# Kernel tuning notes

Measured on AMD Instinct MI355X. Metric: run time of the kernel, lower is better.

Reference implementation:

```python
import jax, jax.numpy as jnp
from jax import lax
import numpy as np

D_MODEL = 1024
BATCH = 16
SEQ = 256
DEPTH = 2
DEC_BATCH = 4
DEC_SEQ = 1024

F32 = jnp.float32
GRID_W = 64
N_MIXERS = 4
W_GRP = D_MODEL // N_MIXERS
N_HEADS = 4
HEAD_V = W_GRP // N_HEADS
HGRN_DK = HEAD_V
GLA_DK = HEAD_V // 2
GLA_RANK = 16
GLA_NORMALIZER = 16.0
RG_BLOCKS = N_HEADS
RG_BLOCK = W_GRP // RG_BLOCKS
RG_CONV = 4
RG_C = 8.0
SCONV_W = 3
D_FF = 4 * D_MODEL
CHUNK = 32
EPS = 1e-6
F_FLOOR = 1e-20
SPLIT_SIZES = (
    N_HEADS * HGRN_DK, N_HEADS * HEAD_V, N_HEADS * HGRN_DK, N_HEADS * HGRN_DK, W_GRP,
    N_HEADS * GLA_DK, N_HEADS * GLA_DK, W_GRP, W_GRP, GLA_RANK, GLA_RANK,
    W_GRP, W_GRP,
    W_GRP, W_GRP, W_GRP,
)
PROJ_W = sum(SPLIT_SIZES)


def rmsnorm(x, g):
    xf = x.astype(F32)
    y = xf * lax.rsqrt(jnp.mean(xf * xf, axis=-1, keepdims=True) + EPS)
    return (y * g.astype(F32)).astype(x.dtype)


def to_heads(t):
    b, l, _ = t.shape
    return t.reshape(b, l, N_HEADS, -1).transpose(0, 2, 1, 3)


def head_norm_gate(o, g, gain):
    b, h, l, dv = o.shape
    o = o.transpose(0, 2, 1, 3)
    o = o * lax.rsqrt(jnp.mean(o * o, axis=-1, keepdims=True) + EPS)
    o = o.reshape(b, l, h * dv) * gain.astype(F32)
    return (o * jax.nn.silu(g.astype(F32))).astype(g.dtype)


def chunk_gla(q, k, v, log_a, s0):
    b, h, l, dk = q.shape
    dv = v.shape[-1]
    n = l // CHUNK
    q = q.reshape(b, h, n, CHUNK, dk)
    k = k.reshape(b, h, n, CHUNK, dk)
    v = v.reshape(b, h, n, CHUNK, dv)
    cum = jnp.cumsum(log_a.reshape(b, h, n, CHUNK, dk), axis=3)
    last = cum[:, :, :, -1:, :]
    causal = jnp.tril(jnp.ones((CHUNK, CHUNK), dtype=bool))[:, :, None]
    diff = cum[:, :, :, :, None, :] - cum[:, :, :, None, :, :]
    decay = jnp.where(causal, jnp.exp(jnp.minimum(diff, 0.0)), 0.0)
    scores = jnp.einsum('bhntd,bhnsd,bhntsd->bhnts', q, k, decay)
    o_intra = jnp.einsum('bhnts,bhnse->bhnte', scores, v)
    ds = jnp.einsum('bhncd,bhnce->bhnde', k * jnp.exp(last - cum), v)
    a_chunk = jnp.exp(last[:, :, :, 0, :])

    def step(s, inp):
        a_n, ds_n = inp
        return a_n[..., None] * s + ds_n, s

    s_final, s_in = lax.scan(step, s0, (jnp.moveaxis(a_chunk, 2, 0), jnp.moveaxis(ds, 2, 0)))
    s_in = jnp.moveaxis(s_in, 0, 2)
    o_inter = jnp.einsum('bhntd,bhnde->bhnte', q * jnp.exp(cum), s_in)
    return (o_intra + o_inter).reshape(b, h, l, dv), s_final


def bidirectional_gla(q, v, ks, log_as, s0):
    outs, finals = [], []
    for d in range(2):
        qd, kd, vd, ad = q, ks[d], v, log_as[d]
        if d == 1:
            qd, kd, vd, ad = (jnp.flip(t, axis=2) for t in (qd, kd, vd, ad))
        o, sf = chunk_gla(qd, kd, vd, ad, s0[:, d].astype(F32))
        outs.append(jnp.flip(o, axis=2) if d == 1 else o)
        finals.append(sf)
    return outs[0] + outs[1], jnp.stack(finals, axis=1)


def hgrn2_mixer(q, i, f_fwd, f_bwd, g, lb, norm_g, s0):
    qh = to_heads(q.astype(F32))
    vh = to_heads(i.astype(F32))
    lb = lb.astype(F32)
    ks, las = [], []
    for d, fl in enumerate((f_fwd, f_bwd)):
        f = lb[d] + (1.0 - lb[d]) * jax.nn.sigmoid(fl.astype(F32))
        log_f = jnp.log(jnp.maximum(f, F_FLOOR))
        ks.append(to_heads(1.0 - f))
        las.append(to_heads(log_f))
    o, sf = bidirectional_gla(qh, vh, ks, las, s0)
    return head_norm_gate(o, g, norm_g), sf


def gla_mixer(q, k, v, g, a_fwd, a_bwd, wa2, ba2, norm_g, s0):
    qh = to_heads(q.astype(F32)) * (GLA_DK ** -0.5)
    kh = to_heads(k.astype(F32))
    vh = to_heads(v.astype(F32))
    las = [to_heads(jax.nn.log_sigmoid((a @ wa2[d] + ba2[d]).astype(F32)) / GLA_NORMALIZER)
           for d, a in enumerate((a_fwd, a_bwd))]
    o, sf = bidirectional_gla(qh, vh, [kh, kh], las, s0)
    return head_norm_gate(o, g, norm_g), sf


def causal_conv(u, w, bias):
    l = u.shape[1]
    kw = w.shape[0]
    up = jnp.pad(u, ((0, 0), (kw - 1, 0), (0, 0)))
    out = bias
    for j in range(kw):
        out = out + up[:, j:j + l] * w[j]
    return out


def block_diag(x, w, bias):
    b, l, _ = x.shape
    y = jnp.einsum('blnc,ncd->blnd', x.reshape(b, l, RG_BLOCKS, RG_BLOCK), w.astype(F32))
    return y.reshape(b, l, W_GRP) + bias.astype(F32)


def rglru_scan(x, r, ig, lam, h0):
    log_a = -RG_C * r * jax.nn.softplus(-lam)
    a = jnp.exp(log_a)
    bx = jnp.sqrt(-jnp.expm1(2.0 * log_a)) * (ig * x)
    bx = bx.at[:, 0].add(a[:, 0] * h0)

    def combine(e1, e2):
        a1, b1 = e1
        a2, b2 = e2
        return a1 * a2, a2 * b1 + b2

    _, h = lax.associative_scan(combine, (a, bx), axis=1)
    return h, h[:, -1]


def rglru_mixer(u, gate, conv_w, conv_b, w_r, b_r, w_i, b_i, lam, h0):
    u = u.astype(F32)
    outs, finals = [], []
    for d in range(2):
        ud = jnp.flip(u, axis=1) if d == 1 else u
        xc = causal_conv(ud, conv_w[d].astype(F32), conv_b[d].astype(F32))
        r = jax.nn.sigmoid(block_diag(xc, w_r[d], b_r[d]))
        ig = jax.nn.sigmoid(block_diag(xc, w_i[d], b_i[d]))
        h, hf = rglru_scan(xc, r, ig, lam[d].astype(F32), h0[:, d].astype(F32))
        outs.append(jnp.flip(h, axis=1) if d == 1 else h)
        finals.append(hf)
    y = (outs[0] + outs[1]) * jax.nn.gelu(gate.astype(F32))
    return y.astype(gate.dtype), jnp.stack(finals, axis=1)


def short_conv_mixer(bg, cg, v, w, rows):
    u = cg * v
    b, l, ch = u.shape
    u = u.reshape(b, rows, l // rows, ch)
    pad = SCONV_W // 2
    up = jnp.pad(u, ((0, 0), (0, 0), (pad, pad), (0, 0)))
    seg = l // rows
    y = up[:, :, 0:seg] * w[0]
    for j in range(1, SCONV_W):
        y = y + up[:, :, j:j + seg] * w[j]
    return bg * y.reshape(b, l, ch)


def trunk_layer(x, mod, rows, s_hgrn, s_gla, s_rg, lb, norm1_g, norm2_g, w_in, w_out,
                hgrn_norm_g, gla_wa2, gla_ba2, gla_norm_g, rg_conv_w, rg_conv_b,
                rg_w_r, rg_b_r, rg_w_i, rg_b_i, rg_lambda, sconv_w, mlp_w1, mlp_w2):
    shift1, scale1, gate1, shift2, scale2, gate2 = jnp.split(mod[:, None, :], 6, axis=-1)
    h = rmsnorm(x, norm1_g) * (1 + scale1) + shift1
    proj = h @ w_in
    points = np.cumsum(SPLIT_SIZES)[:-1].tolist()
    (a_q, a_i, a_ff, a_fb, a_g, b_q, b_k, b_v, b_g, b_af, b_ab,
     c_x, c_g, d_b, d_c, d_v) = jnp.split(proj, points, axis=-1)
    o_a, sf_a = hgrn2_mixer(a_q, a_i, a_ff, a_fb, a_g, lb, hgrn_norm_g, s_hgrn)
    o_b, sf_b = gla_mixer(b_q, b_k, b_v, b_g, b_af, b_ab, gla_wa2, gla_ba2, gla_norm_g, s_gla)
    o_c, sf_c = rglru_mixer(c_x, c_g, rg_conv_w, rg_conv_b, rg_w_r, rg_b_r, rg_w_i, rg_b_i,
                            rg_lambda, s_rg)
    o_d = short_conv_mixer(d_b, d_c, d_v, sconv_w, rows)
    mix = jnp.concatenate([o_a, o_b, o_c, o_d], axis=-1) @ w_out
    x = x + gate1 * mix
    h2 = rmsnorm(x, norm2_g) * (1 + scale2) + shift2
    ff = jnp.square(jax.nn.relu(h2 @ mlp_w1)) @ mlp_w2
    x = x + gate2 * ff
    return x, sf_a, sf_b, sf_c


def setup_inputs(seed: int = 0) -> dict:
    key = jax.random.key(seed)
    ks = jax.random.split(key, 32)
    D = D_MODEL

    def nrm(k, shape, s):
        return jax.random.normal(k, shape, F32) * s

    def gain(k, shape):
        return 1.0 + 0.1 * jax.random.normal(k, shape, F32)

    u = jax.random.uniform(ks[29], (DEPTH, 2, W_GRP), F32, 0.9, 0.999)
    p_a = u ** (1.0 / RG_C)
    rg_lambda = jnp.log(p_a) - jnp.log1p(-p_a)
    return {
        'x_prompt': nrm(ks[0], (BATCH, SEQ, D), 1.0),
        'x_sample': nrm(ks[1], (DEC_BATCH, DEC_SEQ, D), 1.0),
        'state_hgrn': nrm(ks[2], (DEC_BATCH, DEPTH, 2, N_HEADS, HGRN_DK, HEAD_V), 0.5),
        'state_gla': nrm(ks[3], (DEC_BATCH, DEPTH, 2, N_HEADS, GLA_DK, HEAD_V), 0.5),
        'state_rglru': nrm(ks[4], (DEC_BATCH, DEPTH, 2, W_GRP), 0.5),
        'c': nrm(ks[5], (DEC_BATCH, D), 1.0),
        'c_ctx': nrm(ks[6], (D,), 1.0),
        'norm1_g': gain(ks[7], (DEPTH, D)),
        'norm2_g': gain(ks[8], (DEPTH, D)),
        'ada_w': nrm(ks[9], (DEPTH, D, 6 * D), 0.3 * D ** -0.5),
        'ada_b': nrm(ks[10], (DEPTH, 6 * D), 0.02),
        'w_in': nrm(ks[11], (DEPTH, D, PROJ_W), D ** -0.5),
        'w_out': nrm(ks[12], (DEPTH, D, D), D ** -0.5),
        'hgrn_lb_logits': nrm(ks[13], (DEPTH, 2, W_GRP), 1.0),
        'hgrn_norm_g': gain(ks[14], (DEPTH, W_GRP)),
        'gla_wa2': nrm(ks[15], (DEPTH, 2, GLA_RANK, N_HEADS * GLA_DK), GLA_RANK ** -0.5),
        'gla_ba2': nrm(ks[16], (DEPTH, 2, N_HEADS * GLA_DK), 0.1),
        'gla_norm_g': gain(ks[17], (DEPTH, W_GRP)),
        'rg_conv_w': nrm(ks[18], (DEPTH, 2, RG_CONV, W_GRP), RG_CONV ** -0.5),
        'rg_conv_b': nrm(ks[19], (DEPTH, 2, W_GRP), 0.02),
        'rg_w_r': nrm(ks[20], (DEPTH, 2, RG_BLOCKS, RG_BLOCK, RG_BLOCK), RG_BLOCK ** -0.5),
        'rg_b_r': nrm(ks[21], (DEPTH, 2, W_GRP), 0.02),
        'rg_w_i': nrm(ks[22], (DEPTH, 2, RG_BLOCKS, RG_BLOCK, RG_BLOCK), RG_BLOCK ** -0.5),
        'rg_b_i': nrm(ks[23], (DEPTH, 2, W_GRP), 0.02),
        'rg_lambda': rg_lambda,
        'sconv_w': nrm(ks[24], (DEPTH, SCONV_W, W_GRP), SCONV_W ** -0.5),
        'mlp_w1': nrm(ks[25], (DEPTH, D, D_FF), D ** -0.5),
        'mlp_w2': nrm(ks[26], (DEPTH, D_FF, D), D_FF ** -0.5),
        'final_norm_g': gain(ks[27], (D,)),
    }


def reference(x_prompt, x_sample, state_hgrn, state_gla, state_rglru, c, c_ctx,
              norm1_g, norm2_g, ada_w, ada_b, w_in, w_out, hgrn_lb_logits, hgrn_norm_g,
              gla_wa2, gla_ba2, gla_norm_g, rg_conv_w, rg_conv_b, rg_w_r, rg_b_r,
              rg_w_i, rg_b_i, rg_lambda, sconv_w, mlp_w1, mlp_w2, final_norm_g):
    sm = jax.nn.softmax(hgrn_lb_logits.astype(F32), axis=0)
    lower_bounds = jnp.cumsum(sm, axis=0) - sm[0]
    b_ctx = x_prompt.shape[0]
    rows = x_sample.shape[1] // GRID_W
    zero_h = jnp.zeros((b_ctx, 2, N_HEADS, HGRN_DK, HEAD_V), F32)
    zero_g = jnp.zeros((b_ctx, 2, N_HEADS, GLA_DK, HEAD_V), F32)
    zero_r = jnp.zeros((b_ctx, 2, W_GRP), F32)
    xp, xs = x_prompt, x_sample
    new_h, new_g, new_r = [], [], []
    for l in range(DEPTH):
        lw = (norm1_g[l], norm2_g[l], w_in[l], w_out[l], hgrn_norm_g[l], gla_wa2[l], gla_ba2[l],
              gla_norm_g[l], rg_conv_w[l], rg_conv_b[l], rg_w_r[l], rg_b_r[l], rg_w_i[l],
# ... rest of the reference not shown
```

## Files before the change

### kernel.hip

```cpp
#include <hip/hip_runtime.h>
#include <hip/hip_cooperative_groups.h>
#include <cstdio>
#include <cstdint>
namespace cg = cooperative_groups;

#ifndef MEGA
#define MEGA 1
#endif
#ifndef REPEAT_MASK
#define REPEAT_MASK 0u
#endif

#define DI __device__ __forceinline__
#define LAS __attribute__((address_space(3)))
typedef unsigned short bf16_t;
typedef short bf16x8 __attribute__((ext_vector_type(8)));
typedef float f32x4 __attribute__((ext_vector_type(4)));
typedef float f32x16 __attribute__((ext_vector_type(16)));
typedef unsigned u32x4 __attribute__((ext_vector_type(4)));
typedef unsigned u32x2 __attribute__((ext_vector_type(2)));
typedef __bf16 bf16x2_t __attribute__((ext_vector_type(2)));
typedef float f32x2_t __attribute__((ext_vector_type(2)));

constexpr int NTOK = 8192, DM = 1024, NP = 3584, DFF = 4096;
// ... 302 lines not shown
    const float* mod = (const float*)(p.ws + WS_MOD);
    bf16_t* hm = (bf16_t*)(p.ws + WS_HM);
    const float* g = which == 0 ? p.IN(7) + l * 1024 : (which == 1 ? p.IN(8) + l * 1024 : p.IN(28));
    const bool first = (which == 0 && l == 0), from_in = (l == 0 && which != 2);
    for (int row0 = gw; row0 < NTOK; row0 += 4 * GW) {
        f32x4 v[4][4]; float ss[4];
#pragma unroll
        for (int k = 0; k < 4; ++k) {
            const int row = row0 + k * GW; ss[k] = 0.f;
            if (row < NTOK) {
                const float* xr = from_in ? (row < 4096 ? p.IN(0) + (size_t)row * 1024 : p.IN(1) + (size_t)(row - 4096) * 1024) : p.out + (size_t)row * 1024;
#pragma unroll
                for (int j = 0; j < 4; ++j) v[k][j] = ((const f32x4*)xr)[lane + 64 * j];
                if (!first) {
                    const bf16_t* pr = (const bf16_t*)(p.ws + WS_DSA) + (size_t)row * 1024;
#pragma unroll
                    for (int j = 0; j < 4; ++j) { const u32x2 pp = ((const u32x2*)pr)[lane + 64 * j], pq = ((const u32x2*)(pr + (size_t)NTOK * 1024))[lane + 64 * j];
                        v[k][j].x += __uint_as_float(pp.x << 16) + __uint_as_float(pq.x << 16); v[k][j].y += __uint_as_float(pp.x & 0xffff0000u) + __uint_as_float(pq.x & 0xffff0000u);
                        v[k][j].z += __uint_as_float(pp.y << 16) + __uint_as_float(pq.y << 16); v[k][j].w += __uint_as_float(pp.y & 0xffff0000u) + __uint_as_float(pq.y & 0xffff0000u); }
                }
            }
        }
#pragma unroll
        for (int k = 0; k < 4; ++k) {
            const int row = row0 + k * GW;
            if (row < NTOK) {
#pragma unroll
                for (int j = 0; j < 4; ++j) ss[k] += (v[k][j].x * v[k][j].x + v[k][j].y * v[k][j].y) + (v[k][j].z * v[k][j].z + v[k][j].w * v[k][j].w);
            }
        }
#pragma unroll
        for (int o = 1; o < 64; o <<= 1) {
#pragma unroll
            for (int k = 0; k < 4; ++k) ss[k] += shx(ss[k], lane, o);
        }
#pragma unroll
        for (int k = 0; k < 4; ++k) {
            const int row = row0 + k * GW;
            if (row < NTOK) {
                const float rstd = rsqrtf(ss[k] * (1.f / 1024.f) + 1e-6f);
                if (which == 2) {
                    float* yo = p.out + (size_t)row * 1024;
#pragma unroll
                    for (int j = 0; j < 4; ++j) { const f32x4 gv = ((const f32x4*)g)[lane + 64 * j]; ((f32x4*)yo)[lane + 64 * j] = v[k][j] * rstd * gv; }
                } else {
                    const float* mr = mod + (size_t)(l * 5 + modrow_of(row)) * 6144 + (which == 0 ? 0 : 3072);
#pragma unroll
                    for (int j = 0; j < 4; ++j) { const f32x4 gv = ((const f32x4*)g)[lane + 64 * j]; const f32x4 sh = ((const f32x4*)mr)[lane + 64 * j], sc = ((const f32x4*)(mr + 1024))[lane + 64 * j];
                        const f32x4 hv = v[k][j] * rstd * gv * (sc + 1.f) + sh;
                        u32x2 o; o.x = pk2(hv.x, hv.y); o.y = pk2(hv.z, hv.w);
                        ((u32x2*)(hm + (size_t)row * 1024))[lane + 64 * j] = o;
                        if (!first) ((f32x4*)(p.out + (size_t)row * 1024))[lane + 64 * j] = v[k][j]; }
                }
            }
        }
    }
}

constexpr int M1_TILE_BYTES = 66048, M1_WL_BYTES = 9216;
template <int NCOL8, int NROWS>
DI void stage_tile(const char* proj, LAS unsigned char* tile, int row_first, int col0, int pitchB, int dstB, int s0, int s1, int tid) {
    constexpr int NCH = NCOL8 * NROWS, IT = (NCH + 511) / 512;
    u32x4 v[IT];
#pragma unroll
    for (int i = 0; i < IT; ++i) { const int id = tid + 512 * i; const int row = id / NCOL8, cc = id % NCOL8, t = row_first + row;
        v[i] = (u32x4){0u, 0u, 0u, 0u};
        if (id < NCH && t >= s0 && t < s1) v[i] = *(const u32x4*)(proj + ((size_t)t * NP + col0 + cc * 8) * 2); }
#pragma unroll
    for (int i = 0; i < IT; ++i) { const int id = tid + 512 * i; const int row = id / NCOL8, cc = id % NCOL8;
        if (id < NCH) *(LAS u32x4*)(tile + row * pitchB + dstB + cc * 16) = v[i]; }
}

template <int MIX>
DI void m1_gla_wave(const Params& p, int l, int c, int hd, int dir, const LAS unsigned char* tile, LAS unsigned char* wl, const LAS unsigned char* wlp, int lane) {
    constexpr int DK = MIX == 0 ? 64 : 32, NT = DK / 32, PITCH = DK + 8, TP = MIX == 0 ? 1032 : 552;
    const int r = lane & 31, hh = lane >> 5, tok0 = c * 32;
    const LAS bf16_t* T = (const LAS bf16_t*)tile;
    LAS bf16_t* Qt = (LAS bf16_t*)wl; LAS bf16_t* Kt = Qt + 32 * PITCH;
    char* DS = (char*)(p.ws + (MIX == 0 ? WS_DSA : WS_DSB));
    float* ACH = (float*)(p.ws + (MIX == 0 ? WS_ACHA : WS_ACHB));
    char* QH = (char*)(p.ws + (MIX == 0 ? WS_QHA : WS_QHB));
    float* OI = (float*)(p.ws + WS_OI);
    const int tba = 4 * hh * TP, tb = tba + r;
#define TROW(li) ((8 * ((li) >> 2) + ((li) & 3)) * TP)
    const int vcol = MIX == 0 ? 256 + hd * 64 : 256 + hd * 64;
    bf16x8 vf[2][2];
#pragma unroll
    for (int n = 0; n < 2; ++n)
#pragma unroll
        for (int st = 0; st < 2; ++st)
#pragma unroll
            for (int j = 0; j < 8; ++j) vf[n][st][j] = (short)T[tb + TROW(8 * st + j) + vcol + 32 * n];
    const int qcol = MIX == 0 ? hd * 64 : hd * 32;
#pragma unroll 1
    for (int m = 0; m < NT; ++m) {
        float la[16], kk[16];
        if (MIX == 0) {
            const int zcol = (dir == 0 ? 512 : 768) + hd * 64 + 32 * m;
            const float* lbl = p.IN(13);
            float lb = 0.f;
            if (l == 1) { const int ch = hd * 64 + 32 * m + r; const float l0 = lbl[(0 * 2 + dir) * 256 + ch], l1 = lbl[(1 * 2 + dir) * 256 + ch]; lb = rcpf_(1.f + __expf(l0 - l1)); }
#pragma unroll
            for (int li = 0; li < 16; ++li) { const float z = bf2f(T[tb + TROW(li) + zcol]);
                const float e = __expf(-z), sg = rcpf_(1.f + e), omsg = e * sg;
                const float f = lb + (1.f - lb) * sg; kk[li] = (1.f - lb) * omsg; la[li] = __logf(fmaxf(f, 1e-20f)); }
        } else {
            const int kcol = 128 + hd * 32, acol = 512 + dir * 16;
            float w2[16];
#pragma unroll
            for (int rho = 0; rho < 16; ++rho) w2[rho] = p.IN(15)[((l * 2 + dir) * 16 + rho) * 128 + hd * 32 + r];
            const float ba = p.IN(16)[(l * 2 + dir) * 128 + hd * 32 + r];
#pragma unroll
            for (int li = 0; li < 16; ++li) {
                const u32x4 a0 = *(const LAS u32x4*)(T + tba + TROW(li) + acol), a1 = *(const LAS u32x4*)(T + tba + TROW(li) + acol + 8);
                float w = ba;
#pragma unroll
                for (int qd = 0; qd < 4; ++qd) { w += __uint_as_float(a0[qd] << 16) * w2[2 * qd] + __uint_as_float(a0[qd] & 0xffff0000u) * w2[2 * qd + 1];
                    w += __uint_as_float(a1[qd] << 16) * w2[8 + 2 * qd] + __uint_as_float(a1[qd] & 0xffff0000u) * w2[8 + 2 * qd + 1]; }
                const float ls = fminf(w, 0.f) - __logf(1.f + __expf(-fabsf(w)));
                la[li] = ls * (1.f / 16.f);
                kk[li] = bf2f(T[tb + TROW(li) + kcol]);
            }
        }
        float gs[4], pgs[4];
#pragma unroll
        for (int g = 0; g < 4; ++g) { gs[g] = (la[4 * g] + la[4 * g + 1]) + (la[4 * g + 2] + la[4 * g + 3]); pgs[g] = shx(gs[g], lane, 32); }
        float run = 0.f, half = 0.f; float cum[16];
#pragma unroll
        for (int g = 0; g < 4; ++g) { float b = run + (hh ? pgs[g] : 0.f); run += gs[g] + pgs[g]; if (g == 1) half = run;
#pragma unroll
            for (int i = 0; i < 4; ++i) { b += la[4 * g + i]; cum[4 * g + i] = b; } }
        const float total = run;
        const float ref = dir == 0 ? half : total - half;
        float kh[16];
        const unsigned qhb = MIX == 0 ? (unsigned)((tok0 + 4 * hh) * 512 + dir * 256 + hd * 64 + 32 * m + r) * 2u : (unsigned)((tok0 + 4 * hh) * 256 + dir * 128 + hd * 32 + r) * 2u;
#pragma unroll
        for (int li = 0; li < 16; ++li) {
            const float cv = dir == 0 ? cum[li] : (total - cum[li] + la[li]);
            const float eq = __expf(fminf(cv - ref, 80.f)), ek = __expf(fminf(ref - cv, 80.f));
            const int tkl = 8 * (li >> 2) + (li & 3);
            const float qv = bf2f(T[tb + TROW(li) + qcol + 32 * m]) * (MIX == 1 ? 0.17677669529663687f : 1.f);
            Qt[(tkl + 4 * hh) * PITCH + 32 * m + r] = f2bf(qv * eq);
            Kt[(tkl + 4 * hh) * PITCH + 32 * m + r] = f2bf(kk[li] * ek);
            kh[li] = kk[li] * __expf(total - cv);
            const float qh = qv * __expf(cv);
            *(bf16_t*)(QH + (qhb + (unsigned)(tkl * (MIX == 0 ? 512 : 256) * 2))) = f2bf(qh);
        }
        const bf16x8 khat0 = pack8(kh), khat1 = pack8(kh + 8);
        if (hh == 0) ACH[((c * 4 + hd) * 2 + dir) * DK + 32 * m + r] = __expf(total);
#pragma unroll
        for (int n = 0; n < 2; ++n) {
            f32x16 ds = zero16();
            ds = MFMA32(khat0, vf[n][0], ds); ds = MFMA32(khat1, vf[n][1], ds);
            const unsigned dsb = (unsigned)(((c * 4 + hd) * 2 + dir) * (DK * 64) + (32 * m + 4 * hh) * 64 + 32 * n + r) * 4u;
#pragma unroll
            for (int i = 0; i < 16; ++i) *(float*)(DS + (dsb + (unsigned)(((i & 3) + 8 * (i >> 2)) * 64 * 4))) = ds[i];
        }
    }
#undef TROW
    __builtin_amdgcn_fence(__ATOMIC_RELEASE, "wavefront");
    __builtin_amdgcn_wave_barrier();
    f32x16 pt = zero16();
#pragma unroll
    for (int s = 0; s < DK / 16; ++s) {
        const bf16x8 kfr = *(const LAS bf16x8*)(Kt + r * PITCH + 16 * s + 8 * hh);
        const bf16x8 qfr = *(const LAS bf16x8*)(Qt + r * PITCH + 16 * s + 8 * hh);
        pt = MFMA32(kfr, qfr, pt);
    }
    __builtin_amdgcn_fence(__ATOMIC_RELEASE, "wavefront");
    __builtin_amdgcn_wave_barrier();
    LAS float* ex = (LAS float*)wl; const LAS float* exp_ = (const LAS float*)wlp;
#pragma unroll
    for (int i = 0; i < 16; ++i) { const int srow = crow(i, hh); const bool keep = dir == 0 ? (srow <= r) : (srow >= r); pt[i] = keep ? pt[i] : 0.f; ex[i * 64 + lane] = pt[i]; }
    __syncthreads();
    float ptv[16];
#pragma unroll
    for (int i = 0; i < 16; ++i) ptv[i] = pt[i] + exp_[i * 64 + lane];
    const bf16x8 pf0 = pack8(ptv), pf1 = pack8(ptv + 8);
    float* oi = OI + (size_t)((MIX * 256 + c) * 4 + hd) * 2048;
    {
        f32x16 ot = zero16();
        const bf16x8 va = dir == 0 ? vf[0][0] : vf[1][0], vb = dir == 0 ? vf[0][1] : vf[1][1];
        ot = MFMA32(va, pf0, ot); ot = MFMA32(vb, pf1, ot);
#pragma unroll
        for (int g = 0; g < 4; ++g) *(f32x4*)(oi + ((dir * 4 + g) * 64 + lane) * 4) = (f32x4){ot[4 * g], ot[4 * g + 1], ot[4 * g + 2], ot[4 * g + 3]};
    }
}

DI void m1_rg_wave(const Params& p, int l, int c, int nb, int dir, const LAS unsigned char* tile, int lane) {
    constexpr int TP = 264;
    const int r = lane & 31, hh = lane >> 5, tok0 = c * 32;
    const LAS bf16_t* T = (const LAS bf16_t*)tile;
    float* HL = (float*)(p.ws + WS_HL); float* CP = (float*)(p.ws + WS_CP);
    float* RAGA = (float*)(p.ws + WS_RAGA); float* RAGH = (float*)(p.ws + WS_RAGH);
    const int sgn = dir ? -1 : 1, lbase = dir ? 31 : 0;
    const float* cw = p.IN(18) + (size_t)(l * 2 + dir) * 4 * 256;
    const float* cb = p.IN(19) + (size_t)(l * 2 + dir) * 256;
    bf16x8 af[4];
    const int trow = lbase + sgn * r + 3;
#pragma unroll
    for (int s = 0; s < 4; ++s) {
        const int ch0 = 64 * nb + 16 * s + 8 * hh;
        float xc[8];
        { const f32x4 b0 = *(const f32x4*)(cb + ch0), b1 = *(const f32x4*)(cb + ch0 + 4);
          xc[0] = b0.x; xc[1] = b0.y; xc[2] = b0.z; xc[3] = b0.w; xc[4] = b1.x; xc[5] = b1.y; xc[6] = b1.z; xc[7] = b1.w; }
#pragma unroll
        for (int tap = 0; tap < 4; ++tap) {
            const u32x4 uu = *(const LAS u32x4*)(T + (trow + sgn * (tap - 3)) * TP + ch0);
            const f32x4 w0 = *(const f32x4*)(cw + tap * 256 + ch0), w1 = *(const f32x4*)(cw + tap * 256 + ch0 + 4);
            xc[0] += w0.x * __uint_as_float(uu.x << 16); xc[1] += w0.y * __uint_as_float(uu.x & 0xffff0000u);
            xc[2] += w0.z * __uint_as_float(uu.y << 16); xc[3] += w0.w * __uint_as_float(uu.y & 0xffff0000u);
            xc[4] += w1.x * __uint_as_float(uu.z << 16); xc[5] += w1.y * __uint_as_float(uu.z & 0xffff0000u);
            xc[6] += w1.z * __uint_as_float(uu.w << 16); xc[7] += w1.w * __uint_as_float(uu.w & 0xffff0000u);
        }
        af[s] = pack8(xc);
    }
    const float* wr_ = p.IN(20) + (size_t)((l * 2 + dir) * 4 + nb) * 4096;
    const float* wi_ = p.IN(22) + (size_t)((l * 2 + dir) * 4 + nb) * 4096;
#pragma unroll 1
    for (int n = 0; n < 2; ++n) {
        f32x16 rr = zero16(), ri = zero16();
#pragma unroll
        for (int s = 0; s < 4; ++s) {
            float br_[8], bi_[8];
#pragma unroll
            for (int j = 0; j < 8; ++j) { br_[j] = wr_[(16 * s + 8 * hh + j) * 64 + 32 * n + r]; bi_[j] = wi_[(16 * s + 8 * hh + j) * 64 + 32 * n + r]; }
            rr = MFMA32(af[s], pack8(br_), rr); ri = MFMA32(af[s], pack8(bi_), ri);
        }
        const int ch = 64 * nb + 32 * n + r;
        const float cbv = cb[ch]; float cwv[4];
#pragma unroll
        for (int tap = 0; tap < 4; ++tap) cwv[tap] = cw[tap * 256 + ch];
        const float brv = p.IN(21)[(l * 2 + dir) * 256 + ch], biv = p.IN(23)[(l * 2 + dir) * 256 + ch];
        const float lam = p.IN(24)[(l * 2 + dir) * 256 + ch];
        const float c8 = -8.f * log1pf(__expf(-lam));
        float a[16], bx[16];
#pragma unroll
        for (int li = 0; li < 16; ++li) {
            const int tr = lbase + sgn * (8 * (li >> 2) + 4 * hh + (li & 3)) + 3;
            float xcv = cbv;
#pragma unroll
            for (int tap = 0; tap < 4; ++tap) xcv += cwv[tap] * bf2f(T[(tr + sgn * (tap - 3)) * TP + ch]);
            const float rv = sigmoidf_(rr[li] + brv), iv = sigmoidf_(ri[li] + biv);
            const float loga = c8 * rv;
            a[li] = __expf(loga); bx[li] = __builtin_amdgcn_sqrtf(om_exp(2.f * loga)) * iv * xcv;
        }
        float Ag[4], Bg[4], pA[4], pB[4];
#pragma unroll
        for (int g = 0; g < 4; ++g) { float hl = 0.f, ap = 1.f;
#pragma unroll
            for (int i = 0; i < 4; ++i) { hl = a[4 * g + i] * hl + bx[4 * g + i]; ap *= a[4 * g + i]; }
            Ag[g] = ap; Bg[g] = hl; pA[g] = shx(ap, lane, 32); pB[g] = shx(hl, lane, 32); }
        float Hrun = 0.f, Prun = 1.f;
        const bool first = (hh == 0);
#pragma unroll
        for (int g = 0; g < 4; ++g) {
            const float A0 = first ? Ag[g] : pA[g], B0 = first ? Bg[g] : pB[g];
            const float A1 = first ? pA[g] : Ag[g], B1 = first ? pB[g] : Bg[g];
            float hcur = first ? Hrun : (A0 * Hrun + B0), pcur = first ? Prun : Prun * A0;
            Hrun = A1 * (A0 * Hrun + B0) + B1; Prun = Prun * A0 * A1;
#pragma unroll
            for (int i = 0; i < 4; ++i) { hcur = a[4 * g + i] * hcur + bx[4 * g + i]; pcur *= a[4 * g + i];
                const int tg = tok0 + lbase + sgn * (8 * g + 4 * hh + i);
                HL[((size_t)dir * NTOK + tg) * 256 + ch] = hcur; CP[((size_t)dir * NTOK + tg) * 256 + ch] = pcur; }
        }
        if (hh == 0) { RAGA[(c * 2 + dir) * 256 + ch] = Prun; RAGH[(c * 2 + dir) * 256 + ch] = Hrun; }
    }
}

DI void phase_m1(const Params& p, int l, LAS unsigned char* lds, const int tid) {
    const int lane = tid & 63, wid = __builtin_amdgcn_readfirstlane(tid >> 6);
    const char* proj = (const char*)(p.ws + WS_BIG);
    LAS unsigned char* tile = lds;
    LAS unsigned char* wl = lds + M1_TILE_BYTES + wid * M1_WL_BYTES;
    LAS unsigned char* wlp = lds + M1_TILE_BYTES + (wid ^ 1) * M1_WL_BYTES;
    for (int c = blockIdx.x; c < 256; c += gridDim.x) {
        int ln = lane, td = tid; asm volatile("" : "+v"(ln), "+v"(td));
        const int tok0 = c * 32;
        int s0, s1;
        if (c < 128) { s0 = (c >> 3) * 256; s1 = s0 + 256; } else { s0 = 4096 + ((c - 128) >> 5) * 1024; s1 = s0 + 1024; }
        stage_tile<128, 32>(proj, tile, tok0, 0, 2064, 0, 0, NTOK, td);
        __syncthreads();
        m1_gla_wave<0>(p, l, c, wid >> 1, wid & 1, tile, wl, wlp, ln);
        __builtin_amdgcn_sched_barrier(0); asm volatile("" : "+v"(ln), "+v"(td));
        stage_tile<64, 32>(proj, tile, tok0, B_Q, 1104, 0, 0, NTOK, td);
        stage_tile<4, 32>(proj, tile, tok0, B_AF, 1104, 1024, 0, NTOK, td);
        __syncthreads();
        m1_gla_wave<1>(p, l, c, wid >> 1, wid & 1, tile, wl, wlp, ln);
        __builtin_amdgcn_sched_barrier(0); asm volatile("" : "+v"(ln), "+v"(td));
        stage_tile<32, 38>(proj, tile, tok0 - 3, C_X, 528, 0, s0, s1, td);
        __syncthreads();
        m1_rg_wave(p, l, c, wid >> 1, wid & 1, tile, ln);
        __syncthreads();
    }
}

DI void m2_chain4(const Params& p, int l, int id4) {
    const int sq = id4 / 12288; int rem = id4 % 12288;
    int mix, hd, dir, de;
    if (rem < 8192) { mix = 0; hd = rem >> 11; dir = (rem >> 10) & 1; de = (rem & 1023) * 4; }
    else { rem -= 8192; mix = 1; hd = rem >> 10; dir = (rem >> 9) & 1; de = (rem & 511) * 4; }
    const int dk = mix == 0 ? 64 : 32, d = de >> 6;
    float* DS = (float*)(p.ws + (mix == 0 ? WS_DSA : WS_DSB));
    const float* ACH = (const float*)(p.ws + (mix == 0 ? WS_ACHA : WS_ACHB));
    float zf = 0.f; asm volatile("" : "+v"(zf));
    int c0, N; f32x4 S = {zf, zf, zf, zf};
    if (sq < 16) { c0 = sq * 8; N = 8; }
    else { c0 = 128 + (sq - 16) * 32; N = 32; const int b = sq - 16;
        S = mix == 0 ? *(const f32x4*)(p.IN(2) + (size_t)((((b * 2 + l) * 2 + dir) * 4 + hd)) * 4096 + de) : *(const f32x4*)(p.IN(3) + (size_t)((((b * 2 + l) * 2 + dir) * 4 + hd)) * 2048 + de); }
    for (int n0 = 0; n0 < N; n0 += 8) {
        f32x4 v[8]; float av[8];
#pragma unroll
        for (int i = 0; i < 8; ++i) { const int n = n0 + i, c = c0 + (dir == 0 ? n : N - 1 - n); const size_t ui = (size_t)((c * 4 + hd) * 2 + dir);
            v[i] = *(const f32x4*)(DS + ui * (dk * 64) + de); av[i] = ACH[ui * dk + d]; }
#pragma unroll
        for (int i = 0; i < 8; ++i) { const int n = n0 + i, c = c0 + (dir == 0 ? n : N - 1 - n); const size_t ui = (size_t)((c * 4 + hd) * 2 + dir);
            *(f32x4*)(DS + ui * (dk * 64) + de) = S; S = S * av[i] + v[i]; }
    }
    if (sq < 16) { const int b = sq;
        if (mix == 0) *(f32x4*)(p.out + OUT_SH + (size_t)((((b * 2 + l) * 2 + dir) * 4 + hd)) * 4096 + de) = S;
        else *(f32x4*)(p.out + OUT_SG + (size_t)((((b * 2 + l) * 2 + dir) * 4 + hd)) * 2048 + de) = S; }
}
DI void phase_m2(const Params& p, int l, const int tid) {
    const int gt = blockIdx.x * 512 + tid, GT = gridDim.x * 512;
    constexpr int NLAT = 4 * 12288, NCTX = 16 * 12288;
    if (GT >= 2 * NLAT) {
        if (gt < NLAT) m2_chain4(p, l, NCTX + gt);
        else for (int id = gt - NLAT; id < NCTX; id += GT - NLAT) m2_chain4(p, l, id);
    } else {
        for (int id = gt; id < NCTX + NLAT; id += GT) m2_chain4(p, l, id);
    }
    float* RAGH = (float*)(p.ws + WS_RAGH); const float* RAGA = (const float*)(p.ws + WS_RAGA);
    for (int id = GT - 1 - gt; id < 20 * 512; id += GT) {
        const int sq = id / 512, dir = (id >> 8) & 1, ch = id & 255;
        int c0, N; float h = 0.f;
        if (sq < 16) { c0 = sq * 8; N = 8; } else { c0 = 128 + (sq - 16) * 32; N = 32; h = p.IN(4)[((size_t)((sq - 16) * 2 + l) * 2 + dir) * 256 + ch]; }
        for (int n0 = 0; n0 < N; n0 += 8) {
            float v[8], av[8];
#pragma unroll
            for (int i = 0; i < 8; ++i) { const int n = n0 + i, c = c0 + (dir == 0 ? n : N - 1 - n); v[i] = RAGH[(c * 2 + dir) * 256 + ch]; av[i] = RAGA[(c * 2 + dir) * 256 + ch]; }
#pragma unroll
            for (int i = 0; i < 8; ++i) { const int n = n0 + i, c = c0 + (dir == 0 ? n : N - 1 - n); RAGH[(c * 2 + dir) * 256 + ch] = h; h = av[i] * h + v[i]; }
        }
        if (sq < 16) p.out[OUT_SR + ((size_t)(sq * 2 + l) * 2 + dir) * 256 + ch] = h;
    }
}

template <int MIX>
DI void m3_gla_unit(const Params& p, int l, int c, int hd, int lane) {
    constexpr int DK = MIX == 0 ? 64 : 32;
    const int r = lane & 31, hh = lane >> 5, tok0 = c * 32;
    const bf16_t* proj = (const bf16_t*)(p.ws + WS_BIG);
    const float* DS = (const float*)(p.ws + (MIX == 0 ? WS_DSA : WS_DSB));
    const bf16_t* QH = (const bf16_t*)(p.ws + (MIX == 0 ? WS_QHA : WS_QHB));
    const float* oi = (const float*)(p.ws + WS_OI) + (size_t)((MIX * 256 + c) * 4 + hd) * 2048;
    bf16_t* mix = (bf16_t*)(p.ws + WS_HM);
    f32x16 acc[2];
#pragma unroll
    for (int n = 0; n < 2; ++n)
#pragma unroll
        for (int g = 0; g < 4; ++g) { const f32x4 v = *(const f32x4*)(oi + ((n * 4 + g) * 64 + lane) * 4); acc[n][4 * g] = v.x; acc[n][4 * g + 1] = v.y; acc[n][4 * g + 2] = v.z; acc[n][4 * g + 3] = v.w; }
#pragma unroll
    for (int dir = 0; dir < 2; ++dir) {
        const float* sp = DS + (size_t)((c * 4 + hd) * 2 + dir) * (DK * 64);
#pragma unroll
        for (int s = 0; s < DK / 16; ++s) {
            const bf16x8 qf = MIX == 0 ? *(const bf16x8*)(QH + (size_t)(tok0 + r) * 512 + dir * 256 + hd * 64 + 16 * s + 8 * hh)
                                       : *(const bf16x8*)(QH + (size_t)(tok0 + r) * 256 + dir * 128 + hd * 32 + 16 * s + 8 * hh);
#pragma unroll
            for (int n = 0; n < 2; ++n) {
                float sv[8];
#pragma unroll
                for (int j = 0; j < 8; ++j) sv[j] = sp[(16 * s + 8 * hh + j) * 64 + 32 * n + r];
                acc[n] = MFMA32(pack8(sv), qf, acc[n]);
            }
        }
    }
    float ss = 0.f;
#pragma unroll
    for (int n = 0; n < 2; ++n)
#pragma unroll
        for (int i = 0; i < 16; ++i) ss += acc[n][i] * acc[n][i];
    ss += shx(ss, lane, 32);
    const float rstd = rsqrtf(ss * (1.f / 64.f) + 1e-6f);
    const float* gain = (MIX == 0 ? p.IN(14) : p.IN(17)) + l * 256 + hd * 64;
    const bf16_t* grow = proj + (size_t)(tok0 + r) * NP + (MIX == 0 ? A_G : B_G) + hd * 64;
    bf16_t* orow = mix + (size_t)(tok0 + r) * 1024 + MIX * 256 + hd * 64;
#pragma unroll
    for (int n = 0; n < 2; ++n)
#pragma unroll
        for (int g = 0; g < 4; ++g) {
            const int e = 32 * n + 8 * g + 4 * hh;
            const u32x2 gg = *(const u32x2*)(grow + e); const f32x4 gn = *(const f32x4*)(gain + e);
            const float g0 = __uint_as_float(gg.x << 16), g1 = __uint_as_float(gg.x & 0xffff0000u), g2 = __uint_as_float(gg.y << 16), g3 = __uint_as_float(gg.y & 0xffff0000u);
            u32x2 o; o.x = pk2(acc[n][4 * g] * rstd * gn.x * siluf_(g0), acc[n][4 * g + 1] * rstd * gn.y * siluf_(g1));
            o.y = pk2(acc[n][4 * g + 2] * rstd * gn.z * siluf_(g2), acc[n][4 * g + 3] * rstd * gn.w * siluf_(g3));
            *(u32x2*)(orow + e) = o;
        }
}

DI float gelu_tanh(float x) { const float u = 0.7978845608028654f * (x + 0.044715f * x * x * x); const float t = 1.f - 2.f * rcpf_(__expf(2.f * u) + 1.f); return 0.5f * x * (1.f + t); }

DI void phase_m3(const Params& p, int l, const int tid) {
    const int lane = tid & 63, wid = __builtin_amdgcn_readfirstlane(tid >> 6), gw = blockIdx.x * 8 + wid, GW = gridDim.x * 8;
    for (int u = gw; u < 2048; u += GW) {
        const int ty = u & 1, idx = u >> 1, c = idx >> 2, hd = idx & 3;
        int ln = lane; asm volatile("" : "+v"(ln));
        if (ty == 0) m3_gla_unit<0>(p, l, c, hd, ln); else m3_gla_unit<1>(p, l, c, hd, ln);
    }
    const int gt = blockIdx.x * 512 + tid, GT = gridDim.x * 512;
    const bf16_t* proj = (const bf16_t*)(p.ws + WS_BIG);
    bf16_t* mix = (bf16_t*)(p.ws + WS_HM);
    const float* HL = (const float*)(p.ws + WS_HL); const float* CP = (const float*)(p.ws + WS_CP); const float* HIN = (const float*)(p.ws + WS_RAGH);
    for (int id = gt; id < NTOK * 64; id += GT) {
        const int tok = id >> 6, ch = (id & 63) * 4, c = tok >> 5;
        const f32x4 hf = *(const f32x4*)(HL + (size_t)tok * 256 + ch), hb = *(const f32x4*)(HL + ((size_t)NTOK + tok) * 256 + ch);
        const f32x4 cf = *(const f32x4*)(CP + (size_t)tok * 256 + ch), cb = *(const f32x4*)(CP + ((size_t)NTOK + tok) * 256 + ch);
        const f32x4 inf_ = *(const f32x4*)(HIN + (c * 2 + 0) * 256 + ch), inb = *(const f32x4*)(HIN + (c * 2 + 1) * 256 + ch);
        const u32x2 gg = *(const u32x2*)(proj + (size_t)tok * NP + C_G + ch);
        const f32x4 y = hf + cf * inf_ + hb + cb * inb;
        u32x2 o; o.x = pk2(y.x * gelu_tanh(__uint_as_float(gg.x << 16)), y.y * gelu_tanh(__uint_as_float(gg.x & 0xffff0000u)));
        o.y = pk2(y.z * gelu_tanh(__uint_as_float(gg.y << 16)), y.w * gelu_tanh(__uint_as_float(gg.y & 0xffff0000u)));
        *(u32x2*)(mix + (size_t)tok * 1024 + 512 + ch) = o;
    }
    const float* sw = p.IN(25) + l * 3 * 256;
    for (int id = gt; id < NTOK * 64; id += GT) {
        const int tok = id >> 6, ch = (id & 63) * 4;
        const int seg = tok < 4096 ? 256 : 64, pos = tok & (seg - 1);
        f32x4 y = {0.f, 0.f, 0.f, 0.f};
#pragma unroll
        for (int j = 0; j < 3; ++j) {
            const int pp = pos + j - 1;
            if (pp >= 0 && pp < seg) {
                const int tt = tok + j - 1;
                const u32x2 cc = *(const u32x2*)(proj + (size_t)tt * NP + D_C + ch), vv = *(const u32x2*)(proj + (size_t)tt * NP + D_V + ch);
                const f32x4 w = *(const f32x4*)(sw + j * 256 + ch);
                y.x += w.x * __uint_as_float(cc.x << 16) * __uint_as_float(vv.x << 16); y.y += w.y * __uint_as_float(cc.x & 0xffff0000u) * __uint_as_float(vv.x & 0xffff0000u);
                y.z += w.z * __uint_as_float(cc.y << 16) * __uint_as_float(vv.y << 16); y.w += w.w * __uint_as_float(cc.y & 0xffff0000u) * __uint_as_float(vv.y & 0xffff0000u);
            }
        }
        const u32x2 bb = *(const u32x2*)(proj + (size_t)tok * NP + D_B + ch);
        u32x2 o; o.x = pk2(y.x * __uint_as_float(bb.x << 16), y.y * __uint_as_float(bb.x & 0xffff0000u));
        o.y = pk2(y.z * __uint_as_float(bb.y << 16), y.w * __uint_as_float(bb.y & 0xffff0000u));
        *(u32x2*)(mix + (size_t)tok * 1024 + 768 + ch) = o;
    }
}

__global__ void __launch_bounds__(512, 2) fwd_kernel(Params pin) {
    extern __shared__ __attribute__((aligned(16))) unsigned char lds_raw[];
    LAS unsigned char* lds = (LAS unsigned char*)lds_raw;
    cg::grid_group grid = cg::this_grid();
    const int G = gridDim.x, bid = blockIdx.x;
    volatile LAS unsigned* bst = (volatile LAS unsigned*)(lds + LDS_BYTES - 16);
    if (threadIdx.x < 4) bst[threadIdx.x] = 0u;
    __syncthreads();
    const XcdBarrier xbar = xcd_barrier_post((unsigned*)(pin.ws + WS_BAR), bst);
    int nsync = 0;
    for (int ph2 = 2 * pin.ph_lo; ph2 < 2 * pin.ph_hi; ++ph2) {
        const int ph = ph2 >> 1;
        if ((ph2 & 1) && !((REPEAT_MASK >> ph) & 1u)) continue;
        size_t zo = 0; asm volatile("" : "+s"(zo));
        int tid = threadIdx.x; asm volatile("" : "+v"(tid));
        Params p = pin; p.ws += zo; p.out += zo; p.zo = zo;
        const float* mod = (const float*)(p.ws + WS_MOD);
        bf16_t* hm = (bf16_t*)(p.ws + WS_HM); bf16_t* big = (bf16_t*)(p.ws + WS_BIG);
        if (ph == 0) phase_p0(p, lds, tid);
        else if (ph == 19) phase_norm(p, 0, 2, tid);
        else {
            const int l = (ph - 1) / 9, s = (ph - 1) % 9;
            pg8::StaticOrder S;
            if (s == 0) phase_norm(p, l, 0, tid);
            else if (s == 1) { pg8::Gemm g{hm, (const bf16_t*)(p.ws + WS_WIN) + (size_t)l * NP * 1024, NTOK, NP, 1024, 1024}; S.init(NTOK, NP, G, bid);
                pg8::EpiBf16<0> E{big, NP}; pg8::gemm_phase(lds, g, S, E, tid); }
            else if (s == 2) phase_m1(p, l, lds, tid);
            else if (s == 3) phase_m2(p, l, tid);
            else if (s == 4) phase_m3(p, l, tid);
            else if (s == 5) { pg8::Gemm g{hm, (const bf16_t*)(p.ws + WS_WOUT) + (size_t)l * 1024 * 1024, NTOK, 1024, 512, 1024}; S.init(NTOK, 1024, G, bid, 2);
                pg8::EpiResid E{mod + (size_t)l * 5 * 6144 + 2048, (bf16_t*)(p.ws + WS_DSA)}; pg8::gemm_phase(lds, g, S, E, tid); }
            else if (s == 6) phase_norm(p, l, 1, tid);
            else if (s == 7) { pg8::Gemm g{hm, (const bf16_t*)(p.ws + WS_W1) + (size_t)l * 4096 * 1024, NTOK, DFF, 1024, 1024}; S.init(NTOK, DFF, G, bid);
                pg8::EpiBf16<1> E{big, DFF}; pg8::gemm_phase(lds, g, S, E, tid); }
            else { pg8::Gemm g{big, (const bf16_t*)(p.ws + WS_W2) + (size_t)l * 1024 * 4096, NTOK, 1024, 2048, DFF}; S.init(NTOK, 1024, G, bid, 2);
                pg8::EpiResid E{mod + (size_t)l * 5 * 6144 + 5120, (bf16_t*)(p.ws + WS_DSA)}; pg8::gemm_phase(lds, g, S, E, tid); }
        }
        if (ph2 + 2 < 2 * pin.ph_hi || (!(ph2 & 1) && ((REPEAT_MASK >> ph) & 1u))) { if (nsync == 0) grid.sync(); else xcd_barrier(xbar); ++nsync; }
    }
}

extern "C" void kernel_launch(void* const* d_in, const int* in_sizes, int n_in, void* d_out, int out_size, void* d_ws, size_t ws_size, hipStream_t stream) {
    static int grid = 0;
    if (grid == 0) {
        if (n_in != 29 || ws_size < WS_END) { fprintf(stderr, "kernel_launch: unexpected n_in %d / ws %zu\n", n_in, ws_size); grid = -1; return; }
        int dev = 0, cus = 0, per_cu = 0;
        hipGetDevice(&dev); hipDeviceGetAttribute(&cus, hipDeviceAttributeMultiprocessorCount, dev);
        if (hipFuncSetAttribute((const void*)fwd_kernel, hipFuncAttributeMaxDynamicSharedMemorySize, LDS_BYTES) != hipSuccess) { fprintf(stderr, "kernel_launch: hipFuncSetAttribute failed\n"); grid = -1; return; }
        if (hipOccupancyMaxActiveBlocksPerMultiprocessor(&per_cu, (const void*)fwd_kernel, 512, LDS_BYTES) != hipSuccess || per_cu < 1) { fprintf(stderr, "kernel_launch: occupancy query says %d\n", per_cu); per_cu = 1; }
        (void)hipGetLastError();
        grid = cus * 1;
        if (grid <= 0) grid = 256;
    }
    if (grid < 0) return;
    if (hipMemsetAsync((char*)d_ws + WS_BAR, 0, 16384, stream) != hipSuccess) { fprintf(stderr, "kernel_launch: memset failed\n"); return; }
    Params p{};
    for (int i = 0; i < 29; ++i) p.in[i] = (const float*)d_in[i];
    p.out = (float*)d_out; p.ws = (unsigned char*)d_ws;
#if MEGA
    p.ph_lo = 0; p.ph_hi = 20;
    void* args[] = {&p};
    hipError_t e = hipLaunchCooperativeKernel((const void*)fwd_kernel, dim3(grid), dim3(512), args, LDS_BYTES, stream);
    if (e != hipSuccess) fprintf(stderr, "cooperative launch failed: %s (grid %d)\n", hipGetErrorString(e), grid);
#else
    for (int ph = 0; ph < 20; ++ph) { p.ph_lo = ph; p.ph_hi = ph + 1; hipLaunchKernelGGL(fwd_kernel, dim3(grid), dim3(512), LDS_BYTES, stream, p); }
#endif
}
```

Before: 903.2 us.

## Store chunk GLA/HGRN state deltas as bf16 in MFMA fragment layout

Per-chunk state deltas (DS) are now written as packed bf16 in the exact lane order that the m3 MFMA A-operand load expects, replacing strided fp32 scalar stores. The m2 prefix-scan chain is rewritten so each thread handles 8 state elements matching one fragment (vector 16-byte bf16 load/store), and the final pass loads one bf16x8 per MFMA instead of 8 strided fp32 gathers. The aim is to halve DS traffic and remove uncoalesced scalar accesses across three phases. In exchange, the scanned prefix states are rounded to bf16 before use, and the latent-first work scheduling in m2 is replaced by a simple reversed grid-stride loop.

```diff
diff --git a/kernel.hip b/kernel.hip
--- a/kernel.hip
+++ b/kernel.hip
@@ -478,9 +478,10 @@
         for (int n = 0; n < 2; ++n) {
             f32x16 ds = zero16();
             ds = MFMA32(khat0, vf[n][0], ds); ds = MFMA32(khat1, vf[n][1], ds);
-            const unsigned dsb = (unsigned)(((c * 4 + hd) * 2 + dir) * (DK * 64) + (32 * m + 4 * hh) * 64 + 32 * n + r) * 4u;
-#pragma unroll
-            for (int i = 0; i < 16; ++i) *(float*)(DS + (dsb + (unsigned)(((i & 3) + 8 * (i >> 2)) * 64 * 4))) = ds[i];
+            const unsigned dsb = (unsigned)(((c * 4 + hd) * 2 + dir) * (DK * 64) * 2) + (unsigned)((n * (DK / 16) + 2 * m) * 1024 + r * 16 + hh * 8);
+#pragma unroll
+            for (int g = 0; g < 4; ++g) { u32x2 w; w.x = pk2(ds[4 * g], ds[4 * g + 1]); w.y = pk2(ds[4 * g + 2], ds[4 * g + 3]);
+                *(u32x2*)(DS + (dsb + (unsigned)((g >> 1) * 1024 + (g & 1) * 512))) = w; }
         }
     }
 #undef TROW
@@ -621,41 +622,47 @@
     }
 }
 
-DI void m2_chain4(const Params& p, int l, int id4) {
-    const int sq = id4 / 12288; int rem = id4 % 12288;
-    int mix, hd, dir, de;
-    if (rem < 8192) { mix = 0; hd = rem >> 11; dir = (rem >> 10) & 1; de = (rem & 1023) * 4; }
-    else { rem -= 8192; mix = 1; hd = rem >> 10; dir = (rem >> 9) & 1; de = (rem & 511) * 4; }
-    const int dk = mix == 0 ? 64 : 32, d = de >> 6;
-    float* DS = (float*)(p.ws + (mix == 0 ? WS_DSA : WS_DSB));
+DI void m2_chain8(const Params& p, int l, int id) {
+    const int sq = id / 6144; int rem = id % 6144;
+    const int hd = rem / 1536, dir = (rem / 768) & 1; int f = rem % 768;
+    const int mix = f < 512 ? 0 : 1; if (mix) f -= 512;
+    const int dk = mix == 0 ? 64 : 32, S_ = dk / 16;
+    const int lane_ = f & 63, ns = f >> 6, n = ns / S_, s = ns % S_;
+    const int d0 = 16 * s + 8 * (lane_ >> 5), e = 32 * n + (lane_ & 31);
+    char* DS = (char*)(p.ws + (mix == 0 ? WS_DSA : WS_DSB));
     const float* ACH = (const float*)(p.ws + (mix == 0 ? WS_ACHA : WS_ACHB));
     float zf = 0.f; asm volatile("" : "+v"(zf));
-    int c0, N; f32x4 S = {zf, zf, zf, zf};
+    float S[8];
+#pragma unroll
+    for (int j = 0; j < 8; ++j) S[j] = zf;
+    int c0, N;
     if (sq < 16) { c0 = sq * 8; N = 8; }
     else { c0 = 128 + (sq - 16) * 32; N = 32; const int b = sq - 16;
-        S = mix == 0 ? *(const f32x4*)(p.IN(2) + (size_t)((((b * 2 + l) * 2 + dir) * 4 + hd)) * 4096 + de) : *(const f32x4*)(p.IN(3) + (size_t)((((b * 2 + l) * 2 + dir) * 4 + hd)) * 2048 + de); }
+        const float* s0p = mix == 0 ? p.IN(2) + (size_t)((((b * 2 + l) * 2 + dir) * 4 + hd)) * 4096 : p.IN(3) + (size_t)((((b * 2 + l) * 2 + dir) * 4 + hd)) * 2048;
+#pragma unroll
+        for (int j = 0; j < 8; ++j) S[j] = s0p[(d0 + j) * 64 + e]; }
     for (int n0 = 0; n0 < N; n0 += 8) {
-        f32x4 v[8]; float av[8];
-#pragma unroll
-        for (int i = 0; i < 8; ++i) { const int n = n0 + i, c = c0 + (dir == 0 ? n : N - 1 - n); const size_t ui = (size_t)((c * 4 + hd) * 2 + dir);
-            v[i] = *(const f32x4*)(DS + ui * (dk * 64) + de); av[i] = ACH[ui * dk + d]; }
-#pragma unroll
-        for (int i = 0; i < 8; ++i) { const int n = n0 + i, c = c0 + (dir == 0 ? n : N - 1 - n); const size_t ui = (size_t)((c * 4 + hd) * 2 + dir);
-            *(f32x4*)(DS + ui * (dk * 64) + de) = S; S = S * av[i] + v[i]; }
+        u32x4 v[8]; f32x4 a0[8], a1[8];
+#pragma unroll
+        for (int i = 0; i < 8; ++i) { const int nn = n0 + i, c = c0 + (dir == 0 ? nn : N - 1 - nn); const size_t ui = (size_t)((c * 4 + hd) * 2 + dir);
+            v[i] = *(const u32x4*)(DS + ui * (dk * 128) + f * 16); a0[i] = *(const f32x4*)(ACH + ui * dk + d0); a1[i] = *(const f32x4*)(ACH + ui * dk + d0 + 4); }
+#pragma unroll
+        for (int i = 0; i < 8; ++i) { const int nn = n0 + i, c = c0 + (dir == 0 ? nn : N - 1 - nn); const size_t ui = (size_t)((c * 4 + hd) * 2 + dir);
+            u32x4 o; o.x = pk2(S[0], S[1]); o.y = pk2(S[2], S[3]); o.z = pk2(S[4], S[5]); o.w = pk2(S[6], S[7]);
+            *(u32x4*)(DS + ui * (dk * 128) + f * 16) = o;
+            S[0] = a0[i].x * S[0] + __uint_as_float(v[i].x << 16); S[1] = a0[i].y * S[1] + __uint_as_float(v[i].x & 0xffff0000u);
+            S[2] = a0[i].z * S[2] + __uint_as_float(v[i].y << 16); S[3] = a0[i].w * S[3] + __uint_as_float(v[i].y & 0xffff0000u);
+            S[4] = a1[i].x * S[4] + __uint_as_float(v[i].z << 16); S[5] = a1[i].y * S[5] + __uint_as_float(v[i].z & 0xffff0000u);
+            S[6] = a1[i].z * S[6] + __uint_as_float(v[i].w << 16); S[7] = a1[i].w * S[7] + __uint_as_float(v[i].w & 0xffff0000u); }
     }
     if (sq < 16) { const int b = sq;
-        if (mix == 0) *(f32x4*)(p.out + OUT_SH + (size_t)((((b * 2 + l) * 2 + dir) * 4 + hd)) * 4096 + de) = S;
-        else *(f32x4*)(p.out + OUT_SG + (size_t)((((b * 2 + l) * 2 + dir) * 4 + hd)) * 2048 + de) = S; }
+        float* op = mix == 0 ? p.out + OUT_SH + (size_t)((((b * 2 + l) * 2 + dir) * 4 + hd)) * 4096 : p.out + OUT_SG + (size_t)((((b * 2 + l) * 2 + dir) * 4 + hd)) * 2048;
+#pragma unroll
+        for (int j = 0; j < 8; ++j) op[(d0 + j) * 64 + e] = S[j]; }
 }
 DI void phase_m2(const Params& p, int l, const int tid) {
     const int gt = blockIdx.x * 512 + tid, GT = gridDim.x * 512;
-    constexpr int NLAT = 4 * 12288, NCTX = 16 * 12288;
-    if (GT >= 2 * NLAT) {
-        if (gt < NLAT) m2_chain4(p, l, NCTX + gt);
-        else for (int id = gt - NLAT; id < NCTX; id += GT - NLAT) m2_chain4(p, l, id);
-    } else {
-        for (int id = gt; id < NCTX + NLAT; id += GT) m2_chain4(p, l, id);
-    }
+    for (int id = gt; id < 20 * 6144; id += GT) m2_chain8(p, l, 20 * 6144 - 1 - id);
     float* RAGH = (float*)(p.ws + WS_RAGH); const float* RAGA = (const float*)(p.ws + WS_RAGA);
     for (int id = GT - 1 - gt; id < 20 * 512; id += GT) {
         const int sq = id / 512, dir = (id >> 8) & 1, ch = id & 255;
@@ -677,7 +684,7 @@
     constexpr int DK = MIX == 0 ? 64 : 32;
     const int r = lane & 31, hh = lane >> 5, tok0 = c * 32;
     const bf16_t* proj = (const bf16_t*)(p.ws + WS_BIG);
-    const float* DS = (const float*)(p.ws + (MIX == 0 ? WS_DSA : WS_DSB));
+    const bf16_t* DS = (const bf16_t*)(p.ws + (MIX == 0 ? WS_DSA : WS_DSB));
     const bf16_t* QH = (const bf16_t*)(p.ws + (MIX == 0 ? WS_QHA : WS_QHB));
     const float* oi = (const float*)(p.ws + WS_OI) + (size_t)((MIX * 256 + c) * 4 + hd) * 2048;
     bf16_t* mix = (bf16_t*)(p.ws + WS_HM);
@@ -688,17 +695,15 @@
         for (int g = 0; g < 4; ++g) { const f32x4 v = *(const f32x4*)(oi + ((n * 4 + g) * 64 + lane) * 4); acc[n][4 * g] = v.x; acc[n][4 * g + 1] = v.y; acc[n][4 * g + 2] = v.z; acc[n][4 * g + 3] = v.w; }
 #pragma unroll
     for (int dir = 0; dir < 2; ++dir) {
-        const float* sp = DS + (size_t)((c * 4 + hd) * 2 + dir) * (DK * 64);
+        const bf16_t* sp = DS + (size_t)((c * 4 + hd) * 2 + dir) * (DK * 64);
 #pragma unroll
         for (int s = 0; s < DK / 16; ++s) {
             const bf16x8 qf = MIX == 0 ? *(const bf16x8*)(QH + (size_t)(tok0 + r) * 512 + dir * 256 + hd * 64 + 16 * s + 8 * hh)
                                        : *(const bf16x8*)(QH + (size_t)(tok0 + r) * 256 + dir * 128 + hd * 32 + 16 * s + 8 * hh);
 #pragma unroll
             for (int n = 0; n < 2; ++n) {
-                float sv[8];
-#pragma unroll
-                for (int j = 0; j < 8; ++j) sv[j] = sp[(16 * s + 8 * hh + j) * 64 + 32 * n + r];
-                acc[n] = MFMA32(pack8(sv), qf, acc[n]);
+                const bf16x8 sf = *(const bf16x8*)(sp + ((n * (DK / 16) + s) * 64 + lane) * 8);
+                acc[n] = MFMA32(sf, qf, acc[n]);
             }
         }
     }
```

Result: no change. 894.0 us (-1.0%).
